# Performance work log

Hardware: AMD Instinct MI355X
Metric: run time of the kernel (lower is better)

## Reference

```python
"""Hybrid diffusion / flow-matching backbone over latent tokens with an un-noised context prefix.

DEPTH interleaved layers: even layers use a bidirectional HGRN2 gated linear recurrence
(state expansion, chunkwise form), odd layers use a short gated convolution mixer
(y = W_out(B * conv3(C * xin))). Every layer is followed by a squared-ReLU MLP. Pre-RMSNorm
with adaLN shift/scale/gate from SiLU(c) for latent tokens and SiLU(c_ctx) for context tokens.
Context tokens pass through the same weights and read only context; latent recurrent scans
start from the final context state of their direction.

Inputs: x (B, SEQ, D), c (B, D), ctx (B, CTX_LEN, D), c_ctx (D,), per-layer weights.
Output: latent stream (B, SEQ, D) after a final RMSNorm.
"""
import jax, jax.numpy as jnp
from jax import lax

D_MODEL = 1024
BATCH = 4
SEQ = 8192
DEPTH = 4

GRID_W = 64
CTX_LEN = 256
N_MIXERS = 2
HGRN_HEAD_DIM = 128
HGRN_HEADS = D_MODEL // HGRN_HEAD_DIM
CHUNK = 64
CONV_WIDTH = 3
D_FF = 4 * D_MODEL
N_REC_LAYERS = (DEPTH + N_MIXERS - 1) // N_MIXERS
N_CONV_LAYERS = DEPTH // N_MIXERS
EPS = 1e-6


def _rmsnorm(x, gain):
    x32 = x.astype(jnp.float32)
    y = x32 * lax.rsqrt(jnp.mean(x32 * x32, axis=-1, keepdims=True) + EPS)
    return (y * gain.astype(jnp.float32)).astype(x.dtype)


def _modulate(h, shift, scale):
    return h * (1 + scale) + shift


def _mlp(h, w1, w2):
    return jnp.square(jax.nn.relu(h @ w1)) @ w2


def _heads(t):
    return t.reshape(*t.shape[:-1], HGRN_HEADS, HGRN_HEAD_DIM).astype(jnp.float32)


def _to_chunks(t):
    b, l, h, e = t.shape
    return t.reshape(b, l // CHUNK, CHUNK, h, e).transpose(1, 0, 3, 2, 4)


def _gla_chunkwise(q, k, v, g, s0):
    '''S_t = diag(exp(g_t)) S_{t-1} + k_t^T v_t ; o_t = q_t S_t.
    q, k, g: (B, L, H, K); v: (B, L, H, V); s0: (B, H, K, V). Returns o (B, L, H, V), S_L.'''
    bsz, l, h, _ = q.shape
    lower = jnp.tril(jnp.ones((CHUNK, CHUNK), dtype=bool))

    def step(s, blk):
        qb, kb, vb, gb = blk
        cum = jnp.cumsum(gb, axis=2)
        ref = cum[:, :, CHUNK // 2 - 1:CHUNK // 2]
        last = cum[:, :, -1:]
        o_inter = jnp.einsum('bhck,bhkv->bhcv', qb * jnp.exp(cum), s)
        scores = jnp.einsum('bhck,bhsk->bhcs', qb * jnp.exp(cum - ref), kb * jnp.exp(ref - cum))
        scores = jnp.where(lower, scores, 0.0)
        o_intra = jnp.einsum('bhcs,bhsv->bhcv', scores, vb)
        s_new = jnp.exp(last[:, :, 0, :, None]) * s + jnp.einsum(
            'bhsk,bhsv->bhkv', kb * jnp.exp(last - cum), vb)
        return s_new, o_inter + o_intra

    s_fin, o = lax.scan(step, s0, (_to_chunks(q), _to_chunks(k), _to_chunks(v), _to_chunks(g)))
    o = o.transpose(1, 0, 3, 2, 4).reshape(bsz, l, h, v.shape[-1])
    return o, s_fin


def _gla_final_state(k, v, g):
    cum = jnp.cumsum(g, axis=1)
    return jnp.einsum('blhk,blhv->bhkv', k * jnp.exp(cum[:, -1:] - cum), v)


def _flip(t, direction):
    return jnp.flip(t, axis=1) if direction == 1 else t


def _hgrn2_inputs(h, w_in, lb, with_query):
    n_parts = 5 if with_query else 3
    parts = jnp.split(h @ w_in[:, :n_parts * D_MODEL], n_parts, axis=-1)
    v = _heads(parts[2])
    dirs = []
    for d in range(2):
        lb_d = lb[d].reshape(HGRN_HEADS, HGRN_HEAD_DIM)
        f = lb_d + (1.0 - lb_d) * jax.nn.sigmoid(_heads(parts[d]))
        dirs.append((1.0 - f, jnp.log(f)))
    if with_query:
        return v, dirs, jax.nn.silu(_heads(parts[3])), parts[4]
    return v, dirs, None, None


def _hgrn2_readout(o, gate, gnorm, w_out, dtype):
    o = o * lax.rsqrt(jnp.mean(o * o, axis=-1, keepdims=True) + EPS)
    o = o * gnorm.astype(jnp.float32).reshape(HGRN_HEADS, HGRN_HEAD_DIM) * jax.nn.silu(_heads(gate))
    return o.reshape(*o.shape[:-2], D_MODEL).astype(dtype) @ w_out


def _hgrn2_mixer(h, hc, w_in, lb, gnorm, w_out, ctx_out):
    '''Bidirectional HGRN2. h: latent (B, L, D); hc: context (B, CTX_LEN, D).
    Each direction: context scan from zero, latent scan from that direction's final context state.'''
    v, dirs, q, gate = _hgrn2_inputs(h, w_in, lb, True)
    vc, dirs_c, qc, gate_c = _hgrn2_inputs(hc, w_in, lb, ctx_out)
    bsz = h.shape[0]
    o_dirs, oc_dirs = [], []
    for d in range(2):
        k, g = dirs[d]
        kc, gc = dirs_c[d]
        if ctx_out:
            s0 = jnp.zeros((bsz, HGRN_HEADS, HGRN_HEAD_DIM, HGRN_HEAD_DIM), jnp.float32)
            oc_d, s_ctx = _gla_chunkwise(_flip(qc, d), _flip(kc, d), _flip(vc, d), _flip(gc, d), s0)
            oc_dirs.append(_flip(oc_d, d))
        else:
            s_ctx = _gla_final_state(_flip(kc, d), _flip(vc, d), _flip(gc, d))
        o_d, _ = _gla_chunkwise(_flip(q, d), _flip(k, d), _flip(v, d), _flip(g, d), s_ctx)
        o_dirs.append(_flip(o_d, d))
    y = _hgrn2_readout(o_dirs[0] + o_dirs[1], gate, gnorm, w_out, h.dtype)
    yc = _hgrn2_readout(oc_dirs[0] + oc_dirs[1], gate_c, gnorm, w_out, hc.dtype) if ctx_out else None
    return y, yc


def _dwconv(z, w, b, axis):
    n = z.shape[axis]
    half = CONV_WIDTH // 2
    pad = [(0, 0)] * z.ndim
    pad[axis] = (half, half)
    zp = jnp.pad(z, pad)
    y = b
    for tap in range(CONV_WIDTH):
        y = y + w[tap] * lax.slice_in_dim(zp, tap, tap + n, axis=axis)
    return y


def _shortconv_mixer(h, w_in, w, b, w_out, axis):
    gate_b, gate_c, xin = jnp.split(h @ w_in, 3, axis=-1)
    return (gate_b * _dwconv(gate_c * xin, w, b, axis)) @ w_out


def setup_inputs(seed: int = 0) -> dict:
    key = jax.random.key(seed)
    ks = jax.random.split(key, 19)
    nrm = jax.random.normal
    f32 = jnp.float32
    d = D_MODEL
    return {
        'x': nrm(ks[0], (BATCH, SEQ, d), f32),
        'c': nrm(ks[1], (BATCH, d), f32),
        'ctx': nrm(ks[2], (BATCH, CTX_LEN, d), f32),
        'c_ctx': nrm(ks[3], (d,), f32),
        'ada_w': nrm(ks[4], (DEPTH, d, 6 * d), f32) * (0.5 * d ** -0.5),
        'ada_b': 0.02 * nrm(ks[5], (DEPTH, 6 * d), f32),
        'norm1': 1.0 + 0.02 * nrm(ks[6], (DEPTH, d), f32),
        'norm2': 1.0 + 0.02 * nrm(ks[7], (DEPTH, d), f32),
        'norm_f': 1.0 + 0.02 * nrm(ks[8], (d,), f32),
        'mlp_w1': nrm(ks[9], (DEPTH, d, D_FF), f32) * d ** -0.5,
        'mlp_w2': nrm(ks[10], (DEPTH, D_FF, d), f32) * D_FF ** -0.5,
        'hgrn_w_in': nrm(ks[11], (N_REC_LAYERS, d, 5 * d), f32) * d ** -0.5,
        'hgrn_lb': nrm(ks[12], (2, N_REC_LAYERS, d), f32),
        'hgrn_gnorm': 1.0 + 0.02 * nrm(ks[13], (N_REC_LAYERS, d), f32),
        'hgrn_w_out': nrm(ks[14], (N_REC_LAYERS, d, d), f32) * d ** -0.5,
        'conv_w_in': nrm(ks[15], (N_CONV_LAYERS, d, 3 * d), f32) * d ** -0.5,
        'conv_w': nrm(ks[16], (N_CONV_LAYERS, CONV_WIDTH, d), f32) * CONV_WIDTH ** -0.5,
        'conv_b': 0.02 * nrm(ks[17], (N_CONV_LAYERS, d), f32),
        'conv_w_out': nrm(ks[18], (N_CONV_LAYERS, d, d), f32) * d ** -0.5,
    }


def reference(x, c, ctx, c_ctx, ada_w, ada_b, norm1, norm2, norm_f, mlp_w1, mlp_w2,
              hgrn_w_in, hgrn_lb, hgrn_gnorm, hgrn_w_out, conv_w_in, conv_w, conv_b, conv_w_out):
    bsz, seq, _ = x.shape
    rows = seq // GRID_W
    lb_p = jax.nn.softmax(hgrn_lb.astype(jnp.float32), axis=1)
    lower_bounds = jnp.cumsum(lb_p, axis=1) - lb_p[:, :1]
    silu_c = jax.nn.silu(c)
    silu_cc = jax.nn.silu(c_ctx)
    last_rec = ((DEPTH - 1) // N_MIXERS) * N_MIXERS
    x_ctx = ctx
    for i in range(DEPTH):
        j = i // N_MIXERS
        recurrent = i % N_MIXERS == 0
        ctx_live = i < last_rec
        sh1, sc1, g1, sh2, sc2, g2 = jnp.split((silu_c @ ada_w[i] + ada_b[i])[:, None, :], 6, axis=-1)
        h = _modulate(_rmsnorm(x, norm1[i]), sh1, sc1)
        if ctx_live or recurrent:
            csh1, csc1, cg1, csh2, csc2, cg2 = jnp.split(silu_cc @ ada_w[i] + ada_b[i], 6)
            hc = _modulate(_rmsnorm(x_ctx, norm1[i]), csh1, csc1)
        if recurrent:
            y, yc = _hgrn2_mixer(h, hc, hgrn_w_in[j], lower_bounds[:, j], hgrn_gnorm[j],
                                 hgrn_w_out[j], ctx_live)
        else:
            axis = 2 if j % 2 == 0 else 1
            y = _shortconv_mixer(h.reshape(bsz, rows, GRID_W, D_MODEL), conv_w_in[j], conv_w[j],
                                 conv_b[j], conv_w_out[j], axis).reshape(bsz, seq, D_MODEL)
            yc = _shortconv_mixer(hc, conv_w_in[j], conv_w[j], conv_b[j], conv_w_out[j], 1) if ctx_live else None
        x = x + g1 * y
        x = x + g2 * _mlp(_modulate(_rmsnorm(x, norm2[i]), sh2, sc2), mlp_w1[i], mlp_w2[i])
        if ctx_live:
            x_ctx = x_ctx + cg1 * yc
            x_ctx = x_ctx + cg2 * _mlp(_modulate(_rmsnorm(x_ctx, norm2[i]), csh2, csc2), mlp_w1[i], mlp_w2[i])
    return _rmsnorm(x, norm_f)
```

## Files before the change

### kernel.hip

```cpp
#include <hip/hip_runtime.h>
#include <hip/hip_cooperative_groups.h>
#include <cstdio>
namespace cg = cooperative_groups;

#define LAS __attribute__((address_space(3)))
typedef unsigned short bf16_t;
typedef short bf16x8 __attribute__((ext_vector_type(8)));
typedef float f32x4 __attribute__((ext_vector_type(4)));
typedef unsigned u32x4 __attribute__((ext_vector_type(4)));
typedef unsigned u32x2 __attribute__((ext_vector_type(2)));

constexpr int DM = 1024, NB = 4, SEQ = 8192, CTXL = 256, DFF = 4096;
constexpr int ML = NB * SEQ;
constexpr int MC = NB * CTXL;
constexpr int MT = ML + MC;
constexpr float EPS = 1e-6f;

constexpr size_t WS_X = 0;
constexpr size_t WS_Z = WS_X + (size_t)MT * DM * 4;
constexpr size_t WS_WIN = WS_Z + (size_t)MT * 5120 * 2;
constexpr size_t WS_WOUT = WS_WIN + (size_t)5120 * 1024 * 2;
constexpr size_t WS_W1 = WS_WOUT + (size_t)1024 * 1024 * 2;
constexpr size_t WS_W2 = WS_W1 + (size_t)4096 * 1024 * 2;
constexpr size_t WS_DB = WS_W2 + (size_t)4096 * 1024 * 2;
constexpr size_t WS_MOD = WS_DB + (size_t)2048 * 128 * 4;
constexpr size_t WS_LB = WS_MOD + (size_t)4 * 5 * 6144 * 4;
constexpr size_t WS_BAR = WS_LB + (size_t)2 * 2 * 1024 * 4;
constexpr size_t WS_END = WS_BAR + (size_t)3456 * 4;

constexpr int LDS_MAIN = 131072;
constexpr int LDS_BYTES = LDS_MAIN + 16;

struct Params { const float* in[19]; float* out; unsigned char* ws; };

__device__ __forceinline__ float bf2f(bf16_t b) { return __uint_as_float(((unsigned)b) << 16); }
__device__ __forceinline__ bf16_t f2bf(float f) { unsigned u = __float_as_uint(f); u += 0x7FFFu + ((u >> 16) & 1u); return (bf16_t)(u >> 16); }
__device__ __forceinline__ unsigned pk2(float lo, float hi) { return (unsigned)f2bf(lo) | ((unsigned)f2bf(hi) << 16); }
__device__ __forceinline__ float sigmoidf_(float z) { return 1.0f / (1.0f + __expf(-z)); }
__device__ __forceinline__ float siluf_(float z) { return z / (1.0f + __expf(-z)); }

namespace pg8 {
constexpr int BM = 256, BK = 64, HALF = 128, HTB = HALF * BK * 2, NXCD = 8, WGM = 8;
__device__ __forceinline__ int lds_byte(int r, int c) { const int st = (r >> 4) * 2 + (c >> 5), rr = r & 15, cc = c & 31, ob = rr * 64 + cc * 2; return st * 1024 + (ob ^ (((ob >> 9) & 1) << 5)); }
__device__ __forceinline__ void stage_rc(int b, int& R, int& C) { const int st = b / 1024, sb = b % 1024, swz = sb ^ (((sb >> 9) & 1) << 5); R = (st >> 1) * 16 + swz / 64; C = (st & 1) * 32 + (swz % 64) / 2; }
__device__ __forceinline__ int perm32(int rho) { const int n = rho >> 4, i = rho & 15; return 8 * (i >> 2) + 4 * n + (i & 3); }

struct Unit { int pm, pn; };
struct Gemm { const bf16_t* A; const bf16_t* Bt; int M, N, K, lda; };

struct StaticOrder {
    int nM, nN, nwg, G, c;
    __device__ void init(int M, int N, int G_, int c_) { nM = M / BM; nN = N / BM; nwg = nM * nN; G = G_; c = c_; }
    __device__ bool next(int i, Unit& u) const {
        const long L = (long)i * G + c; if (L >= nwg) return false;
        int wgid = (int)L; { const int q = nwg / NXCD, r = nwg % NXCD, xcd = wgid % NXCD, off = wgid / NXCD; wgid = (xcd < r ? xcd * (q + 1) : r * (q + 1) + (xcd - r) * q) + off; }
        const int nig = WGM * nN, gid = wgid / nig, fm = gid * WGM, gsz = (nM - fm) < WGM ? (nM - fm) : WGM;
        u.pm = fm + ((wgid % nig) % gsz); u.pn = (wgid % nig) / gsz; return true;
    }
};

template <class Epi>
__device__ __forceinline__ void gemm_phase(LAS unsigned char* lds, const Gemm g, const StaticOrder& S, const Epi& E) {
    int tid_ = threadIdx.x; asm volatile("" : "+v"(tid_));
    const int tid = tid_, wid = __builtin_amdgcn_readfirstlane(tid >> 6), lane = tid & 63, wr = wid >> 2, wc = wid & 3, fr = lane & 15, fq = lane >> 4;
    const int K = g.K, nt = K / BK, lda = g.lda;
    unsigned voffA[2], voffB[2];
#pragma unroll
    for (int i = 0; i < 2; ++i) { int R, C; stage_rc(tid * 16 + i * 8192, R, C); const int Rb = Epi::PERM ? ((R & ~31) + perm32(R & 31)) : R;
        voffA[i] = (unsigned)(R * lda + C) * 2u; voffB[i] = (unsigned)(Rb * K + C) * 2u; }
    const size_t kstep = (size_t)(BK * 2);
    const size_t hstepA = (size_t)HALF * lda * 2, hstepB = (size_t)HALF * K * 2;
    const size_t tstepA = 2 * hstepA, tstepB = 2 * hstepB;
    const unsigned ldsw = (unsigned)wid * 1024u;
    const int aoff = lds_byte(wr * 64 + fr, fq * 8), boff = lds_byte(wc * 32 + fr, fq * 8);
#define PG8_SA(b, h) (((b) * 2 + (h)) * HTB)
#define PG8_SB(b, h) ((4 + (b) * 2 + (h)) * HTB)
#define PG8_STAGE(bufoff, gbase, voff) do { _Pragma("unroll") for (int _i = 0; _i < 2; ++_i) \
        __builtin_amdgcn_global_load_lds((const unsigned*)((const char*)(gbase) + (voff)[_i]), (LAS unsigned*)(lds + (bufoff) + ldsw + _i * 8192), 16, 0, 0); } while (0)
#define PG8_LDA(dst, b, h) do { _Pragma("unroll") for (int m = 0; m < 4; ++m) _Pragma("unroll") for (int k = 0; k < 2; ++k) dst[m][k] = *(const LAS bf16x8*)(lds + PG8_SA(b, h) + aoff + m * 2048 + k * 1024); } while (0)
#define PG8_LDB(dst, b, h) do { _Pragma("unroll") for (int n = 0; n < 2; ++n) _Pragma("unroll") for (int k = 0; k < 2; ++k) dst[n][k] = *(const LAS bf16x8*)(lds + PG8_SB(b, h) + boff + n * 2048 + k * 1024); } while (0)
#define PG8_MMA(ai, bj, At, Bt) do { __builtin_amdgcn_s_setprio(1); _Pragma("unroll") for (int m = 0; m < 4; ++m) _Pragma("unroll") for (int n = 0; n < 2; ++n) _Pragma("unroll") for (int k = 0; k < 2; ++k) \
        acc[ai][bj][m][n] = __builtin_amdgcn_mfma_f32_16x16x32_bf16(Bt[n][k], At[m][k], acc[ai][bj][m][n], 0, 0, 0); __builtin_amdgcn_s_setprio(0); } while (0)
#define PG8_WAIT_V(n) asm volatile("s_waitcnt vmcnt(" #n ")" ::: "memory")
#define PG8_WAIT_L(n) asm volatile("s_waitcnt lgkmcnt(" #n ")" ::: "memory")
#define PG8_BAR __builtin_amdgcn_s_barrier()
#define PG8_SCHED __builtin_amdgcn_sched_barrier(0)
    Unit cur, nxt; int ui = 0;
    if (!S.next(0, cur)) return;
    f32x4 acc[2][2][4][2];
#pragma unroll
    for (int a = 0; a < 2; ++a)
#pragma unroll
        for (int b = 0; b < 2; ++b)
// ... 258 lines not shown
        if (it < t0) cvt_tile(win, Nin, 1024, Win_t, it >> 4, it & 15, rec ? 0 : 1, T);
        else if (it < t1) { const int q = it - t0; cvt_tile(wout, 1024, 1024, Wout_t, q >> 4, q & 15, 0, T); }
        else if (it < t2) { const int q = it - t1; cvt_tile(w1, 4096, 1024, W1_t, q >> 4, q & 15, 0, T); }
        else { const int q = it - t2; cvt_tile(w2, 1024, 4096, W2_t, q >> 6, q & 63, 0, T); }
    }
}

__device__ __forceinline__ void phase_norm(const float* srcL, const float* srcC, int M, const float* gain, const float* mod, int shoff, int scoff, bf16_t* HA) {
    int tid_ = threadIdx.x; asm volatile("" : "+v"(tid_));
    const int lane = tid_ & 63, gw = blockIdx.x * 8 + (tid_ >> 6), nw = gridDim.x * 8;
    for (int r = gw; r < M; r += nw) {
        const float* xr = r < ML ? srcL + (size_t)r * DM : srcC + (size_t)(r - ML) * DM;
        const int bb = r < ML ? (r >> 13) : 4;
        const float* mp = mod + (size_t)bb * 6144;
        f32x4 v[4]; float ss = 0.f;
#pragma unroll
        for (int i = 0; i < 4; ++i) { v[i] = *(const f32x4*)(xr + i * 256 + lane * 4); ss += v[i][0] * v[i][0] + v[i][1] * v[i][1] + v[i][2] * v[i][2] + v[i][3] * v[i][3]; }
#pragma unroll
        for (int o = 32; o >= 1; o >>= 1) ss += __shfl_xor(ss, o);
        const float rstd = rsqrtf(ss * (1.0f / DM) + EPS);
#pragma unroll
        for (int i = 0; i < 4; ++i) {
            const int col = i * 256 + lane * 4;
            const f32x4 g = *(const f32x4*)(gain + col), sc = *(const f32x4*)(mp + scoff + col), sh = *(const f32x4*)(mp + shoff + col);
            float h[4];
#pragma unroll
            for (int q = 0; q < 4; ++q) h[q] = (v[i][q] * rstd * g[q]) * (1.0f + sc[q]) + sh[q];
            u32x2 w; w.x = pk2(h[0], h[1]); w.y = pk2(h[2], h[3]);
            *(u32x2*)(HA + (size_t)r * DM + col) = w;
        }
    }
}
__device__ __forceinline__ void phase_final(const float* X, const float* gain, float* out) {
    int tid_ = threadIdx.x; asm volatile("" : "+v"(tid_));
    const int lane = tid_ & 63, gw = blockIdx.x * 8 + (tid_ >> 6), nw = gridDim.x * 8;
    for (int r = gw; r < ML; r += nw) {
        const float* xr = X + (size_t)r * DM;
        f32x4 v[4]; float ss = 0.f;
#pragma unroll
        for (int i = 0; i < 4; ++i) { v[i] = *(const f32x4*)(xr + i * 256 + lane * 4); ss += v[i][0] * v[i][0] + v[i][1] * v[i][1] + v[i][2] * v[i][2] + v[i][3] * v[i][3]; }
#pragma unroll
        for (int o = 32; o >= 1; o >>= 1) ss += __shfl_xor(ss, o);
        const float rstd = rsqrtf(ss * (1.0f / DM) + EPS);
#pragma unroll
        for (int i = 0; i < 4; ++i) {
            const int col = i * 256 + lane * 4;
            const f32x4 g = *(const f32x4*)(gain + col);
            *(f32x4*)(out + (size_t)r * DM + col) = v[i] * rstd * g;
        }
    }
}

__device__ __forceinline__ void phase_conv(const bf16_t* Z, const float* cw, const float* cb, int axis_rows, int M, bf16_t* HA) {
    int tid_ = threadIdx.x; asm volatile("" : "+v"(tid_));
    const int gt = blockIdx.x * 512 + tid_, nth = gridDim.x * 512;
    for (int it = gt; it < M * 128; it += nth) {
        const int r = it >> 7, c8 = (it & 127) * 8;
        int dlt; bool hasp, hasn;
        if (r < ML) {
            const int t = r & (SEQ - 1);
            if (axis_rows) { dlt = 64; const int gr = t >> 6; hasp = gr > 0; hasn = gr < 127; }
            else { dlt = 1; const int gc = t & 63; hasp = gc > 0; hasn = gc < 63; }
        } else { dlt = 1; const int t = (r - ML) & (CTXL - 1); hasp = t > 0; hasn = t < CTXL - 1; }
        const bf16_t* up = Z + (size_t)r * 2048 + 1024 + c8;
        const u32x4 uc = *(const u32x4*)up;
        u32x4 upv = (u32x4){0u, 0u, 0u, 0u}, unv = (u32x4){0u, 0u, 0u, 0u};
        if (hasp) upv = *(const u32x4*)(up - (size_t)dlt * 2048);
        if (hasn) unv = *(const u32x4*)(up + (size_t)dlt * 2048);
        const u32x4 gb = *(const u32x4*)(Z + (size_t)r * 2048 + c8);
        float o[8];
#pragma unroll
        for (int q = 0; q < 8; ++q) {
            const unsigned sh = (q & 1) * 16;
            const float u0 = __uint_as_float(((upv[q >> 1] >> sh) & 0xFFFFu) << 16), u1 = __uint_as_float(((uc[q >> 1] >> sh) & 0xFFFFu) << 16), u2 = __uint_as_float(((unv[q >> 1] >> sh) & 0xFFFFu) << 16);
            const float g = __uint_as_float(((gb[q >> 1] >> sh) & 0xFFFFu) << 16);
            const int ch = c8 + q;
            o[q] = g * (cb[ch] + cw[ch] * u0 + cw[1024 + ch] * u1 + cw[2048 + ch] * u2);
        }
        u32x4 w; w.x = pk2(o[0], o[1]); w.y = pk2(o[2], o[3]); w.z = pk2(o[4], o[5]); w.w = pk2(o[6], o[7]);
        *(u32x4*)(HA + (size_t)r * DM + c8) = w;
    }
}

constexpr int G_QT = 0, G_KT = 17408, G_KTT = 34816, G_VTT = 53248, G_PP = 71680, G_STT = 80896, G_TOT = 115712, G_SSQ = 117760;
constexpr int PQ = 136, PT = 72;

__device__ __forceinline__ f32x4 mfma16(bf16x8 a, bf16x8 b, f32x4 c) { return __builtin_amdgcn_mfma_f32_16x16x32_bf16(a, b, c, 0, 0, 0); }

template <bool OUT, int D>
__device__ __forceinline__ void gla_chunk(LAS unsigned char* lds, bf16_t* Z, int row0  , int h, f32x4 (&S)[8], float& lastsum, const float* gnorm) {
    int tid_ = threadIdx.x; asm volatile("" : "+v"(tid_));
    const int tid = tid_, lane = tid & 63, w = __builtin_amdgcn_readfirstlane(tid >> 6);
    const int col = tid & 127, tq = tid >> 7;
    const int l15 = lane & 15, lq = lane >> 4;
    LAS bf16_t* QT = (LAS bf16_t*)(lds + G_QT); LAS bf16_t* KT = (LAS bf16_t*)(lds + G_KT); LAS bf16_t* KTT = (LAS bf16_t*)(lds + G_KTT);
    LAS bf16_t* VTT = (LAS bf16_t*)(lds + G_VTT); LAS bf16_t* PP = (LAS bf16_t*)(lds + G_PP); LAS bf16_t* STT = (LAS bf16_t*)(lds + G_STT);
    LAS float* TOT = (LAS float*)(lds + G_TOT); LAS float* SSQ = (LAS float*)(lds + G_SSQ);
    float g[16], q[16], v[16], c[16];
    {
        const bf16_t* zr = Z + (size_t)(row0 + tq * 16) * 5120 + h * 128 + col;
#pragma unroll
        for (int i = 0; i < 16; ++i) {
            g[i] = bf2f(zr[(size_t)i * 5120 + D * 1024]);
            v[i] = bf2f(zr[(size_t)i * 5120 + 2048]);
            if (OUT) q[i] = bf2f(zr[(size_t)i * 5120 + 3072]); else q[i] = 0.f;
        }
    }
    if (D == 0) { c[0] = g[0];
#pragma unroll
        for (int i = 1; i < 16; ++i) c[i] = c[i - 1] + g[i];
        TOT[tq * 128 + col] = c[15];
    } else { c[15] = g[15];
#pragma unroll
        for (int i = 14; i >= 0; --i) c[i] = c[i + 1] + g[i];
        TOT[tq * 128 + col] = c[0];
    }
    __syncthreads();
    {
        const float t0 = TOT[col], t1 = TOT[128 + col], t2 = TOT[256 + col], t3 = TOT[384 + col];
        float ref, pre;
        if (D == 0) { ref = t0 + t1; pre = (tq > 0 ? t0 : 0.f) + (tq > 1 ? t1 : 0.f) + (tq > 2 ? t2 : 0.f); }
        else { ref = t2 + t3; pre = (tq < 3 ? t3 : 0.f) + (tq < 2 ? t2 : 0.f) + (tq < 1 ? t1 : 0.f); }
        if (tq == 0) lastsum += (t0 + t1) + (t2 + t3);
        float kt[16];
#pragma unroll
        for (int i = 0; i < 16; ++i) {
            const float cum = pre + c[i];
            const float kk = 1.0f - __expf(g[i]);
            kt[i] = kk * __expf(ref - cum);
            const int t = tq * 16 + i;
            if (OUT) { QT[t * PQ + col] = f2bf(q[i] * __expf(cum - ref)); KT[t * PQ + col] = f2bf(kt[i]); }
        }
        u32x4 a, b;
        a.x = pk2(kt[0], kt[1]); a.y = pk2(kt[2], kt[3]); a.z = pk2(kt[4], kt[5]); a.w = pk2(kt[6], kt[7]);
        b.x = pk2(kt[8], kt[9]); b.y = pk2(kt[10], kt[11]); b.z = pk2(kt[12], kt[13]); b.w = pk2(kt[14], kt[15]);
        *(LAS u32x4*)(KTT + col * PT + tq * 16) = a; *(LAS u32x4*)(KTT + col * PT + tq * 16 + 8) = b;
        a.x = pk2(v[0], v[1]); a.y = pk2(v[2], v[3]); a.z = pk2(v[4], v[5]); a.w = pk2(v[6], v[7]);
        b.x = pk2(v[8], v[9]); b.y = pk2(v[10], v[11]); b.z = pk2(v[12], v[13]); b.w = pk2(v[14], v[15]);
        *(LAS u32x4*)(VTT + col * PT + tq * 16) = a; *(LAS u32x4*)(VTT + col * PT + tq * 16 + 8) = b;
    }
    float el[4];
    {
        float er[4];
#pragma unroll
        for (int j = 0; j < 4; ++j) {
            const int kidx = 16 * w + lq * 4 + j;
            const float a0 = TOT[kidx], a1 = TOT[128 + kidx], a2 = TOT[256 + kidx], a3 = TOT[384 + kidx];
            const float refk = (D == 0) ? (a0 + a1) : (a2 + a3), lrk = (D == 0) ? (a2 + a3) : (a0 + a1);
            er[j] = __expf(refk); el[j] = __expf(lrk);
        }
#pragma unroll
        for (int vt = 0; vt < 8; ++vt) {
#pragma unroll
            for (int j = 0; j < 4; ++j) S[vt][j] *= er[j];
            if (OUT) { u32x2 wv; wv.x = pk2(S[vt][0], S[vt][1]); wv.y = pk2(S[vt][2], S[vt][3]);
                *(LAS u32x2*)(STT + (16 * vt + l15) * PQ + 16 * w + lq * 4) = wv; }
        }
    }
    __syncthreads();
    if (OUT) {
        const int st = w >> 1, ct0 = (w & 1) * 2;
#pragma unroll
        for (int i = 0; i < 2; ++i) {
            const int ct = ct0 + i;
            f32x4 a = (f32x4){0.f, 0.f, 0.f, 0.f};
            const bool zero = (D == 0) ? (st > ct) : (st < ct);
            if (!zero) {
#pragma unroll
                for (int ks = 0; ks < 4; ++ks) {
                    const bf16x8 fa = *(const LAS bf16x8*)(KT + (16 * st + l15) * PQ + ks * 32 + lq * 8);
                    const bf16x8 fb = *(const LAS bf16x8*)(QT + (16 * ct + l15) * PQ + ks * 32 + lq * 8);
                    a = mfma16(fa, fb, a);
                }
                const int cc = 16 * ct + l15;
#pragma unroll
                for (int j = 0; j < 4; ++j) { const int ss = 16 * st + lq * 4 + j; const bool keep = (D == 0) ? (ss <= cc) : (ss >= cc); a[j] = keep ? a[j] : 0.f; }
            }
            u32x2 wv; wv.x = pk2(a[0], a[1]); wv.y = pk2(a[2], a[3]);
            *(LAS u32x2*)(PP + (16 * ct + l15) * PT + 16 * st + lq * 4) = wv;
        }
    }
    {
        bf16x8 fa[2];
#pragma unroll
        for (int ks = 0; ks < 2; ++ks) fa[ks] = *(const LAS bf16x8*)(KTT + (16 * w + l15) * PT + ks * 32 + lq * 8);
#pragma unroll
        for (int vt = 0; vt < 8; ++vt) {
#pragma unroll
            for (int ks = 0; ks < 2; ++ks) {
                const bf16x8 fb = *(const LAS bf16x8*)(VTT + (16 * vt + l15) * PT + ks * 32 + lq * 8);
                S[vt] = mfma16(fa[ks], fb, S[vt]);
            }
#pragma unroll
            for (int j = 0; j < 4; ++j) S[vt][j] *= el[j];
        }
    }
    if (OUT) {
        __syncthreads();
        const int rt = w & 3, vh = (w >> 2) * 4;
        f32x4 o[4];
#pragma unroll
        for (int i = 0; i < 4; ++i) o[i] = (f32x4){0.f, 0.f, 0.f, 0.f};
#pragma unroll
        for (int ks = 0; ks < 2; ++ks) {
            const bf16x8 fa = *(const LAS bf16x8*)(PP + (16 * rt + l15) * PT + ks * 32 + lq * 8);
#pragma unroll
            for (int i = 0; i < 4; ++i) { const bf16x8 fb = *(const LAS bf16x8*)(VTT + (16 * (vh + i) + l15) * PT + ks * 32 + lq * 8); o[i] = mfma16(fa, fb, o[i]); }
        }
#pragma unroll
        for (int ks = 0; ks < 4; ++ks) {
            const bf16x8 fa = *(const LAS bf16x8*)(QT + (16 * rt + l15) * PQ + ks * 32 + lq * 8);
#pragma unroll
            for (int i = 0; i < 4; ++i) { const bf16x8 fb = *(const LAS bf16x8*)(STT + (16 * (vh + i) + l15) * PQ + ks * 32 + lq * 8); o[i] = mfma16(fa, fb, o[i]); }
        }
        bf16_t* zo = Z + (size_t)(row0 + 16 * rt + lq * 4) * 5120 + h * 128 + 16 * vh + l15;
        if (D == 0) {
#pragma unroll
            for (int j = 0; j < 4; ++j)
#pragma unroll
                for (int i = 0; i < 4; ++i) zo[(size_t)j * 5120 + 16 * i] = f2bf(o[i][j]);
        } else {
            __builtin_amdgcn_fence(__ATOMIC_ACQUIRE, "agent");
            float sq[4];
#pragma unroll
            for (int j = 0; j < 4; ++j) { sq[j] = 0.f;
#pragma unroll
                for (int i = 0; i < 4; ++i) { o[i][j] += bf2f(zo[(size_t)j * 5120 + 16 * i]); sq[j] += o[i][j] * o[i][j]; } }
#pragma unroll
            for (int j = 0; j < 4; ++j) { sq[j] += __shfl_xor(sq[j], 1); sq[j] += __shfl_xor(sq[j], 2); sq[j] += __shfl_xor(sq[j], 4); sq[j] += __shfl_xor(sq[j], 8); }
            if (l15 == 0) {
#pragma unroll
                for (int j = 0; j < 4; ++j) SSQ[(w >> 2) * 64 + 16 * rt + lq * 4 + j] = sq[j];
            }
            __syncthreads();
#pragma unroll
            for (int j = 0; j < 4; ++j) {
                const int cidx = 16 * rt + lq * 4 + j;
                const float rstd = rsqrtf((SSQ[cidx] + SSQ[64 + cidx]) * (1.0f / 128.0f) + EPS);
#pragma unroll
                for (int i = 0; i < 4; ++i) {
                    const float gt = bf2f(zo[(size_t)j * 5120 + 4096 + 16 * i]);
                    const float gn = gnorm[h * 128 + 16 * (vh + i) + l15];
                    zo[(size_t)j * 5120 + 1024 + 16 * i] = f2bf(o[i][j] * rstd * gn * gt);
                }
            }
        }
    }
}

__device__ __forceinline__ int sc_rowbase(int b, int jsc) { return jsc == 0 ? ML + b * CTXL : b * SEQ + (jsc - 1) * 256; }

__device__ __forceinline__ void phase_gla1(LAS unsigned char* lds, bf16_t* Z, float* Sbuf, float* Dbuf) {
    int tid_ = threadIdx.x; asm volatile("" : "+v"(tid_));
    const int tid = tid_, lane = tid & 63, w = __builtin_amdgcn_readfirstlane(tid >> 6);
    for (int task = blockIdx.x; task < 2048; task += gridDim.x) {
        const int bhd = task >> 5, p = task & 31, b = bhd >> 4, h = (bhd >> 1) & 7, d = bhd & 1;
        const int jsc = (p == 0) ? 0 : (d == 0 ? p : 33 - p);
        const int rb = sc_rowbase(b, jsc);
        f32x4 S[8];
#pragma unroll
        for (int vt = 0; vt < 8; ++vt) S[vt] = (f32x4){0.f, 0.f, 0.f, 0.f};
        float lastsum = 0.f;
        if (d == 0) { for (int ci = 0; ci < 4; ++ci) gla_chunk<false, 0>(lds, Z, rb + ci * 64, h, S, lastsum, nullptr); }
        else { for (int ci = 3; ci >= 0; --ci) gla_chunk<false, 1>(lds, Z, rb + ci * 64, h, S, lastsum, nullptr); }
        float* sp = Sbuf + (size_t)task * 16384;
#pragma unroll
        for (int vt = 0; vt < 8; ++vt)
#pragma unroll
            for (int j = 0; j < 4; ++j) sp[((w * 8 + vt) * 4 + j) * 64 + lane] = S[vt][j];
        if (tid < 128) Dbuf[(size_t)task * 128 + tid] = __expf(lastsum);
        __syncthreads();
    }
}
__device__ __forceinline__ void phase_gla2(float* Sbuf, const float* Dbuf) {
    int tid_ = threadIdx.x; asm volatile("" : "+v"(tid_));
    const int gt = blockIdx.x * 512 + tid_, nth = gridDim.x * 512;
    for (int idx = gt; idx < 64 * 4096; idx += nth) {
        const int bhd = idx >> 12, e4 = idx & 4095, e = e4 * 4;
        const int k = 16 * (e >> 11) + ((e & 63) >> 4) * 4 + ((e >> 6) & 3);
        f32x4 s = (f32x4){0.f, 0.f, 0.f, 0.f};
        f32x4* sp = (f32x4*)(Sbuf + (size_t)bhd * 32 * 16384) + e4;
        const float* dp = Dbuf + (size_t)bhd * 32 * 128 + k;
#pragma unroll 8
        for (int p = 0; p < 32; ++p) { const float dd = dp[p * 128]; const f32x4 a = sp[(size_t)p * 4096]; s = s * dd + a; sp[(size_t)p * 4096] = s; }
    }
}
__device__ __forceinline__ void phase_gla3(LAS unsigned char* lds, bf16_t* Z, const float* Sbuf, const float* gnorm, int with_ctx) {
    int tid_ = threadIdx.x; asm volatile("" : "+v"(tid_));
    const int tid = tid_, lane = tid & 63, w = __builtin_amdgcn_readfirstlane(tid >> 6);
    const int jlo = with_ctx ? 0 : 1, nj = 33 - jlo;
    for (int task = blockIdx.x; task < 32 * nj; task += gridDim.x) {
        const int bh = task / nj, jsc = jlo + task % nj, b = bh >> 3, h = bh & 7;
        const int rb = sc_rowbase(b, jsc);
        float dummy = 0.f;
#pragma unroll 1
        for (int d = 0; d < 2; ++d) {
            const int p = (jsc == 0) ? 0 : (d == 0 ? jsc : 33 - jsc);
            f32x4 S[8];
            if (p == 0) {
#pragma unroll
                for (int vt = 0; vt < 8; ++vt) S[vt] = (f32x4){0.f, 0.f, 0.f, 0.f};
            } else {
                const float* sp = Sbuf + ((size_t)((bh * 2 + d) * 32 + (p - 1))) * 16384;
#pragma unroll
                for (int vt = 0; vt < 8; ++vt)
#pragma unroll
                    for (int j = 0; j < 4; ++j) S[vt][j] = sp[((w * 8 + vt) * 4 + j) * 64 + lane];
            }
            if (d == 0) { for (int ci = 0; ci < 4; ++ci) gla_chunk<true, 0>(lds, Z, rb + ci * 64, h, S, dummy, gnorm); }
            else { for (int ci = 3; ci >= 0; --ci) gla_chunk<true, 1>(lds, Z, rb + ci * 64, h, S, dummy, gnorm); }
            __syncthreads();
        }
    }
}


#define XB_TMO      128
#define XB_XCNT(j)  (256  + 64 * (j))
#define XB_XSUB(j)  (1280 + 64 * (j))
#define XB_XGEN(j)  (2304 + 64 * (j))
#define XB_TOP      3328
#define XB_TOPGEN   3392
#define XCD_BAR_WORDS 3456
#define XB_SPIN_CAP (1u << 22)
__device__ __forceinline__ unsigned xb_ld(unsigned* p)              { return __hip_atomic_load(p, __ATOMIC_RELAXED, __HIP_MEMORY_SCOPE_AGENT); }
__device__ __forceinline__ unsigned xb_add(unsigned* p, unsigned v) { return __hip_atomic_fetch_add(p, v, __ATOMIC_RELAXED, __HIP_MEMORY_SCOPE_AGENT); }
__device__ __forceinline__ unsigned xb_xcc_id() { return (unsigned)__builtin_amdgcn_s_getreg((3 << 11) | 20) & 0xFu; }
#define XB_SPIN(cond, bar) do { unsigned _sp = 0; while (cond) { __builtin_amdgcn_s_sleep(1); \
    if ((++_sp & 255u) == 0u) { if (xb_ld(&(bar)[XB_TMO])) break; if (_sp > XB_SPIN_CAP) { atomicAdd(&(bar)[XB_TMO], 1u); break; } } } } while (0)
struct XcdBarrier { unsigned* bar; unsigned x; volatile LAS unsigned* st; };
__device__ __forceinline__ XcdBarrier xcd_barrier_post(unsigned* bar, volatile LAS unsigned* st) {
    XcdBarrier b; b.bar = bar; b.x = xb_xcc_id(); b.st = st;
    if (threadIdx.x == 0) (void)xb_add(&bar[XB_XCNT(b.x)], 1u);
    return b;
}
__device__ __forceinline__ void xcd_barrier_complete(unsigned* bar, unsigned x, unsigned& nloc, unsigned& nx) {
    const unsigned G = gridDim.x * gridDim.y * gridDim.z;
    unsigned sum, cnt, mine, sp = 0u;
    for (;;) {
        sum = 0u; cnt = 0u; mine = 0u;
#pragma unroll
        for (unsigned j = 0; j < 16; ++j) { const unsigned c = xb_ld(&bar[XB_XCNT(j)]); sum += c; cnt += (c > 0u) ? 1u : 0u; mine = (j == x) ? c : mine; }
        if (sum == G) break;
        __builtin_amdgcn_s_sleep(1);
        if ((++sp & 255u) == 0u) { if (xb_ld(&bar[XB_TMO])) break; if (sp > XB_SPIN_CAP) { atomicAdd(&bar[XB_TMO], 1u); break; } }
    }
    nloc = mine > 0u ? mine : 1u; nx = cnt > 0u ? cnt : 1u;
}
__device__ __forceinline__ void xcd_barrier(const XcdBarrier& b) {
    asm volatile("s_waitcnt vmcnt(0)" ::: "memory");
    __syncthreads();
    if (threadIdx.x == 0) {
        unsigned* bar = b.bar;
        __builtin_amdgcn_s_waitcnt(0);
        unsigned nloc = b.st[0], nx = b.st[1];
        if (nloc == 0u) { xcd_barrier_complete(bar, b.x, nloc, nx); b.st[0] = nloc; b.st[1] = nx; }
        const unsigned old = xb_add(&bar[XB_XSUB(b.x)], 1u);
        const unsigned gen = old / nloc;
        if (old + 1u == (gen + 1u) * nloc) {
            __builtin_amdgcn_fence(__ATOMIC_RELEASE, "agent");
            asm volatile("s_waitcnt vmcnt(0)" ::: "memory");
            const unsigned og = xb_add(&bar[XB_TOP], 1u);
            const unsigned tg = og / nx;
            if (og + 1u == (tg + 1u) * nx) xb_add(&bar[XB_TOPGEN], 1u);
            else XB_SPIN(xb_ld(&bar[XB_TOPGEN]) == tg, bar);
            __builtin_amdgcn_fence(__ATOMIC_ACQUIRE, "agent");
            xb_add(&bar[XB_XGEN(b.x)], 1u);
            asm volatile("s_waitcnt vmcnt(0)" ::: "memory");
        } else {
            XB_SPIN(xb_ld(&bar[XB_XGEN(b.x)]) == gen, bar);
            __builtin_amdgcn_fence(__ATOMIC_ACQUIRE, "agent");
            asm volatile("s_waitcnt vmcnt(0)" ::: "memory");
        }
    }
    __syncthreads();
}

__global__ void __launch_bounds__(512, 2) mega_fwd(Params p) {
    extern __shared__ __attribute__((aligned(16))) unsigned char lds_raw[];
    LAS unsigned char* lds = (LAS unsigned char*)lds_raw;
    cg::grid_group grid = cg::this_grid();
    unsigned char* ws = p.ws;
    float* X = (float*)(ws + WS_X); bf16_t* Z = (bf16_t*)(ws + WS_Z);
    bf16_t* Win_t = (bf16_t*)(ws + WS_WIN); bf16_t* Wout_t = (bf16_t*)(ws + WS_WOUT); bf16_t* W1_t = (bf16_t*)(ws + WS_W1); bf16_t* W2_t = (bf16_t*)(ws + WS_W2);
    float* Dbuf = (float*)(ws + WS_DB); float* mods = (float*)(ws + WS_MOD); float* lbv = (float*)(ws + WS_LB);
    bf16_t* HA = (bf16_t*)p.out;
    float* Sbuf = p.out;
    const int G = gridDim.x, bx = blockIdx.x;

    volatile LAS unsigned* xst = (volatile LAS unsigned*)(lds + LDS_MAIN);
    if (threadIdx.x == 0) { xst[0] = 0u; xst[1] = 0u; }
    __syncthreads();
    const XcdBarrier xbar = xcd_barrier_post((unsigned*)(ws + WS_BAR), xst);
    phase_ada(p, lds, mods, lbv);
    grid.sync();
// ... 75 lines not shown
```

Before: 6.753 ms.

## Prefetch next GLA chunk into registers and remap threads for packed loads

```diff
diff --git a/kernel.hip b/kernel.hip
--- a/kernel.hip
+++ b/kernel.hip
@@ -9,6 +9,7 @@
 typedef float f32x4 __attribute__((ext_vector_type(4)));
 typedef unsigned u32x4 __attribute__((ext_vector_type(4)));
 typedef unsigned u32x2 __attribute__((ext_vector_type(2)));
+typedef float f32x2 __attribute__((ext_vector_type(2)));
 
 constexpr int DM = 1024, NB = 4, SEQ = 8192, CTXL = 256, DFF = 4096;
 constexpr int ML = NB * SEQ;
@@ -433,73 +434,98 @@
     }
 }
 
-constexpr int G_QT = 0, G_KT = 17408, G_KTT = 34816, G_VTT = 53248, G_PP = 71680, G_STT = 80896, G_TOT = 115712, G_SSQ = 117760;
+constexpr int G_QT = 0, G_KT = 17408, G_KTT = 34816, G_VTT = 53248, G_PP = 71680, G_STT = 80896, G_TOT = 115712, G_SSQ = 119808;
 constexpr int PQ = 136, PT = 72;
 
 __device__ __forceinline__ f32x4 mfma16(bf16x8 a, bf16x8 b, f32x4 c) { return __builtin_amdgcn_mfma_f32_16x16x32_bf16(a, b, c, 0, 0, 0); }
+#define LBAR() do { asm volatile("s_waitcnt lgkmcnt(0)" ::: "memory"); __builtin_amdgcn_s_barrier(); asm volatile("" ::: "memory"); } while (0)
+__device__ __forceinline__ float bflo(unsigned u) { return __uint_as_float(u << 16); }
+__device__ __forceinline__ float bfhi(unsigned u) { return __uint_as_float(u & 0xFFFF0000u); }
+
+struct GlaPF { unsigned g[8], v[8], q[8]; };
+template <bool OUT>
+__device__ __forceinline__ void gla_prefetch(GlaPF& pf, const bf16_t* Z, int row0, int gcol  , int h, int tid) {
+    const bf16_t* zr = Z + (size_t)(row0 + (tid >> 6) * 8) * 5120 + h * 128 + 2 * (tid & 63);
+#pragma unroll
+    for (int i = 0; i < 8; ++i) {
+        pf.g[i] = *(const unsigned*)(zr + (size_t)i * 5120 + gcol);
+        pf.v[i] = *(const unsigned*)(zr + (size_t)i * 5120 + 2048);
+        if (OUT) pf.q[i] = *(const unsigned*)(zr + (size_t)i * 5120 + 3072);
+    }
+}
 
 template <bool OUT, int D>
-__device__ __forceinline__ void gla_chunk(LAS unsigned char* lds, bf16_t* Z, int row0  , int h, f32x4 (&S)[8], float& lastsum, const float* gnorm) {
+__device__ __forceinline__ void gla_chunk(LAS unsigned char* lds, bf16_t* Z, int row0, int h, f32x4 (&S)[8], float (&lastsum)[2], const float* gnorm,
+                                          GlaPF& pf, bool has_next, int nrow0, int ngcol, int nh) {
     int tid_ = threadIdx.x; asm volatile("" : "+v"(tid_));
     const int tid = tid_, lane = tid & 63, w = __builtin_amdgcn_readfirstlane(tid >> 6);
-    const int col = tid & 127, tq = tid >> 7;
+    const int cp = lane, tg = w;
     const int l15 = lane & 15, lq = lane >> 4;
     LAS bf16_t* QT = (LAS bf16_t*)(lds + G_QT); LAS bf16_t* KT = (LAS bf16_t*)(lds + G_KT); LAS bf16_t* KTT = (LAS bf16_t*)(lds + G_KTT);
     LAS bf16_t* VTT = (LAS bf16_t*)(lds + G_VTT); LAS bf16_t* PP = (LAS bf16_t*)(lds + G_PP); LAS bf16_t* STT = (LAS bf16_t*)(lds + G_STT);
     LAS float* TOT = (LAS float*)(lds + G_TOT); LAS float* SSQ = (LAS float*)(lds + G_SSQ);
-    float g[16], q[16], v[16], c[16];
+    float g0[8], g1[8], c0[8], c1[8];
+#pragma unroll
+    for (int i = 0; i < 8; ++i) { g0[i] = bflo(pf.g[i]); g1[i] = bfhi(pf.g[i]); }
+    if (D == 0) { c0[0] = g0[0]; c1[0] = g1[0];
+#pragma unroll
+        for (int i = 1; i < 8; ++i) { c0[i] = c0[i - 1] + g0[i]; c1[i] = c1[i - 1] + g1[i]; }
+        *(LAS f32x2*)(TOT + tg * 128 + 2 * cp) = (f32x2){c0[7], c1[7]};
+    } else { c0[7] = g0[7]; c1[7] = g1[7];
+#pragma unroll
+        for (int i = 6; i >= 0; --i) { c0[i] = c0[i + 1] + g0[i]; c1[i] = c1[i + 1] + g1[i]; }
+        *(LAS f32x2*)(TOT + tg * 128 + 2 * cp) = (f32x2){c0[0], c1[0]};
+    }
+    LBAR();
     {
-        const bf16_t* zr = Z + (size_t)(row0 + tq * 16) * 5120 + h * 128 + col;
-#pragma unroll
-        for (int i = 0; i < 16; ++i) {
-            g[i] = bf2f(zr[(size_t)i * 5120 + D * 1024]);
-            v[i] = bf2f(zr[(size_t)i * 5120 + 2048]);
-            if (OUT) q[i] = bf2f(zr[(size_t)i * 5120 + 3072]); else q[i] = 0.f;
-        }
-    }
-    if (D == 0) { c[0] = g[0];
-#pragma unroll
-        for (int i = 1; i < 16; ++i) c[i] = c[i - 1] + g[i];
-        TOT[tq * 128 + col] = c[15];
-    } else { c[15] = g[15];
-#pragma unroll
-        for (int i = 14; i >= 0; --i) c[i] = c[i + 1] + g[i];
-        TOT[tq * 128 + col] = c[0];
-    }
-    __syncthreads();
-    {
-        const float t0 = TOT[col], t1 = TOT[128 + col], t2 = TOT[256 + col], t3 = TOT[384 + col];
-        float ref, pre;
-        if (D == 0) { ref = t0 + t1; pre = (tq > 0 ? t0 : 0.f) + (tq > 1 ? t1 : 0.f) + (tq > 2 ? t2 : 0.f); }
-        else { ref = t2 + t3; pre = (tq < 3 ? t3 : 0.f) + (tq < 2 ? t2 : 0.f) + (tq < 1 ? t1 : 0.f); }
-        if (tq == 0) lastsum += (t0 + t1) + (t2 + t3);
-        float kt[16];
-#pragma unroll
-        for (int i = 0; i < 16; ++i) {
-            const float cum = pre + c[i];
-            const float kk = 1.0f - __expf(g[i]);
-            kt[i] = kk * __expf(ref - cum);
-            const int t = tq * 16 + i;
-            if (OUT) { QT[t * PQ + col] = f2bf(q[i] * __expf(cum - ref)); KT[t * PQ + col] = f2bf(kt[i]); }
-        }
-        u32x4 a, b;
-        a.x = pk2(kt[0], kt[1]); a.y = pk2(kt[2], kt[3]); a.z = pk2(kt[4], kt[5]); a.w = pk2(kt[6], kt[7]);
-        b.x = pk2(kt[8], kt[9]); b.y = pk2(kt[10], kt[11]); b.z = pk2(kt[12], kt[13]); b.w = pk2(kt[14], kt[15]);
-        *(LAS u32x4*)(KTT + col * PT + tq * 16) = a; *(LAS u32x4*)(KTT + col * PT + tq * 16 + 8) = b;
-        a.x = pk2(v[0], v[1]); a.y = pk2(v[2], v[3]); a.z = pk2(v[4], v[5]); a.w = pk2(v[6], v[7]);
-        b.x = pk2(v[8], v[9]); b.y = pk2(v[10], v[11]); b.z = pk2(v[12], v[13]); b.w = pk2(v[14], v[15]);
-        *(LAS u32x4*)(VTT + col * PT + tq * 16) = a; *(LAS u32x4*)(VTT + col * PT + tq * 16 + 8) = b;
+        float pre0 = 0.f, pre1 = 0.f, ref0 = 0.f, ref1 = 0.f, all0 = 0.f, all1 = 0.f;
+#pragma unroll
+        for (int t = 0; t < 8; ++t) {
+            const f32x2 tv = *(const LAS f32x2*)(TOT + t * 128 + 2 * cp);
+            all0 += tv.x; all1 += tv.y;
+            const bool inref = (D == 0) ? (t < 4) : (t >= 4);
+            if (inref) { ref0 += tv.x; ref1 += tv.y; }
+            const bool inpre = (D == 0) ? (t < tg) : (t > tg);
+            pre0 += inpre ? tv.x : 0.f; pre1 += inpre ? tv.y : 0.f;
+        }
+        if (tg == 0) { lastsum[0] += all0; lastsum[1] += all1; }
+        unsigned kp0[4], kp1[4], vp0[4], vp1[4];
+#pragma unroll
+        for (int i = 0; i < 8; i += 2) {
+            float k0[2], k1[2];
+#pragma unroll
+            for (int u = 0; u < 2; ++u) {
+                const int ii = i + u;
+                const float cum0 = pre0 + c0[ii], cum1 = pre1 + c1[ii];
+                k0[u] = (1.0f - __expf(g0[ii])) * __expf(ref0 - cum0);
+                k1[u] = (1.0f - __expf(g1[ii])) * __expf(ref1 - cum1);
+                const int t = tg * 8 + ii;
+                if (OUT) {
+                    const float q0 = bflo(pf.q[ii]) * __expf(cum0 - ref0), q1 = bfhi(pf.q[ii]) * __expf(cum1 - ref1);
+                    *(LAS unsigned*)(QT + t * PQ + 2 * cp) = pk2(q0, q1);
+                    *(LAS unsigned*)(KT + t * PQ + 2 * cp) = pk2(k0[u], k1[u]);
+                }
+            }
+            kp0[i >> 1] = pk2(k0[0], k0[1]); kp1[i >> 1] = pk2(k1[0], k1[1]);
+            vp0[i >> 1] = (pf.v[i] & 0xFFFFu) | (pf.v[i + 1] << 16); vp1[i >> 1] = (pf.v[i] >> 16) | (pf.v[i + 1] & 0xFFFF0000u);
+        }
+        *(LAS u32x4*)(KTT + (2 * cp) * PT + tg * 8) = (u32x4){kp0[0], kp0[1], kp0[2], kp0[3]};
+        *(LAS u32x4*)(KTT + (2 * cp + 1) * PT + tg * 8) = (u32x4){kp1[0], kp1[1], kp1[2], kp1[3]};
+        *(LAS u32x4*)(VTT + (2 * cp) * PT + tg * 8) = (u32x4){vp0[0], vp0[1], vp0[2], vp0[3]};
+        *(LAS u32x4*)(VTT + (2 * cp + 1) * PT + tg * 8) = (u32x4){vp1[0], vp1[1], vp1[2], vp1[3]};
     }
     float el[4];
     {
+        f32x4 rs = (f32x4){0.f, 0.f, 0.f, 0.f}, ls = (f32x4){0.f, 0.f, 0.f, 0.f};
+#pragma unroll
+        for (int t = 0; t < 8; ++t) {
+            const f32x4 tv = *(const LAS f32x4*)(TOT + t * 128 + 16 * w + lq * 4);
+            const bool inref = (D == 0) ? (t < 4) : (t >= 4);
+            if (inref) rs += tv; else ls += tv;
+        }
         float er[4];
 #pragma unroll
-        for (int j = 0; j < 4; ++j) {
-            const int kidx = 16 * w + lq * 4 + j;
-            const float a0 = TOT[kidx], a1 = TOT[128 + kidx], a2 = TOT[256 + kidx], a3 = TOT[384 + kidx];
-            const float refk = (D == 0) ? (a0 + a1) : (a2 + a3), lrk = (D == 0) ? (a2 + a3) : (a0 + a1);
-            er[j] = __expf(refk); el[j] = __expf(lrk);
-        }
+        for (int j = 0; j < 4; ++j) { er[j] = __expf(rs[j]); el[j] = __expf(ls[j]); }
 #pragma unroll
         for (int vt = 0; vt < 8; ++vt) {
 #pragma unroll
@@ -508,7 +534,15 @@
                 *(LAS u32x2*)(STT + (16 * vt + l15) * PQ + 16 * w + lq * 4) = wv; }
         }
     }
-    __syncthreads();
+    if (has_next) gla_prefetch<OUT>(pf, Z, nrow0, ngcol, nh, tid);
+    const int rt = w & 3, vh = (w >> 2) * 4;
+    bf16_t* zo = Z + (size_t)(row0 + 16 * rt + l15) * 5120 + h * 128 + 16 * vh + 4 * lq;
+    u32x2 ofw[4], gat[4];
+    if (OUT && D == 1) {
+#pragma unroll
+        for (int i = 0; i < 4; ++i) { ofw[i] = *(const u32x2*)(zo + 16 * i); gat[i] = *(const u32x2*)(zo + 4096 + 16 * i); }
+    }
+    LBAR();
     if (OUT) {
         const int st = w >> 1, ct0 = (w & 1) * 2;
 #pragma unroll
@@ -547,53 +581,43 @@
         }
     }
     if (OUT) {
-        __syncthreads();
-        const int rt = w & 3, vh = (w >> 2) * 4;
+        LBAR();
         f32x4 o[4];
 #pragma unroll
         for (int i = 0; i < 4; ++i) o[i] = (f32x4){0.f, 0.f, 0.f, 0.f};
 #pragma unroll
         for (int ks = 0; ks < 2; ++ks) {
-            const bf16x8 fa = *(const LAS bf16x8*)(PP + (16 * rt + l15) * PT + ks * 32 + lq * 8);
-#pragma unroll
-            for (int i = 0; i < 4; ++i) { const bf16x8 fb = *(const LAS bf16x8*)(VTT + (16 * (vh + i) + l15) * PT + ks * 32 + lq * 8); o[i] = mfma16(fa, fb, o[i]); }
+            const bf16x8 fb = *(const LAS bf16x8*)(PP + (16 * rt + l15) * PT + ks * 32 + lq * 8);
+#pragma unroll
+            for (int i = 0; i < 4; ++i) { const bf16x8 fa = *(const LAS bf16x8*)(VTT + (16 * (vh + i) + l15) * PT + ks * 32 + lq * 8); o[i] = mfma16(fa, fb, o[i]); }
         }
 #pragma unroll
         for (int ks = 0; ks < 4; ++ks) {
-            const bf16x8 fa = *(const LAS bf16x8*)(QT + (16 * rt + l15) * PQ + ks * 32 + lq * 8);
-#pragma unroll
-            for (int i = 0; i < 4; ++i) { const bf16x8 fb = *(const LAS bf16x8*)(STT + (16 * (vh + i) + l15) * PQ + ks * 32 + lq * 8); o[i] = mfma16(fa, fb, o[i]); }
-        }
-        bf16_t* zo = Z + (size_t)(row0 + 16 * rt + lq * 4) * 5120 + h * 128 + 16 * vh + l15;
+            const bf16x8 fb = *(const LAS bf16x8*)(QT + (16 * rt + l15) * PQ + ks * 32 + lq * 8);
+#pragma unroll
+            for (int i = 0; i < 4; ++i) { const bf16x8 fa = *(const LAS bf16x8*)(STT + (16 * (vh + i) + l15) * PQ + ks * 32 + lq * 8); o[i] = mfma16(fa, fb, o[i]); }
+        }
         if (D == 0) {
 #pragma unroll
-            for (int j = 0; j < 4; ++j)
-#pragma unroll
-                for (int i = 0; i < 4; ++i) zo[(size_t)j * 5120 + 16 * i] = f2bf(o[i][j]);
+            for (int i = 0; i < 4; ++i) { u32x2 wv; wv.x = pk2(o[i][0], o[i][1]); wv.y = pk2(o[i][2], o[i][3]); *(u32x2*)(zo + 16 * i) = wv; }
         } else {
-            __builtin_amdgcn_fence(__ATOMIC_ACQUIRE, "agent");
-            float sq[4];
-#pragma unroll
-            for (int j = 0; j < 4; ++j) { sq[j] = 0.f;
-#pragma unroll
-                for (int i = 0; i < 4; ++i) { o[i][j] += bf2f(zo[(size_t)j * 5120 + 16 * i]); sq[j] += o[i][j] * o[i][j]; } }
-#pragma unroll
-            for (int j = 0; j < 4; ++j) { sq[j] += __shfl_xor(sq[j], 1); sq[j] += __shfl_xor(sq[j], 2); sq[j] += __shfl_xor(sq[j], 4); sq[j] += __shfl_xor(sq[j], 8); }
-            if (l15 == 0) {
-#pragma unroll
-                for (int j = 0; j < 4; ++j) SSQ[(w >> 2) * 64 + 16 * rt + lq * 4 + j] = sq[j];
-            }
-            __syncthreads();
-#pragma unroll
-            for (int j = 0; j < 4; ++j) {
-                const int cidx = 16 * rt + lq * 4 + j;
-                const float rstd = rsqrtf((SSQ[cidx] + SSQ[64 + cidx]) * (1.0f / 128.0f) + EPS);
-#pragma unroll
-                for (int i = 0; i < 4; ++i) {
-                    const float gt = bf2f(zo[(size_t)j * 5120 + 4096 + 16 * i]);
-                    const float gn = gnorm[h * 128 + 16 * (vh + i) + l15];
-                    zo[(size_t)j * 5120 + 1024 + 16 * i] = f2bf(o[i][j] * rstd * gn * gt);
-                }
+            float sq = 0.f;
+#pragma unroll
+            for (int i = 0; i < 4; ++i) {
+                o[i][0] += bflo(ofw[i].x); o[i][1] += bfhi(ofw[i].x); o[i][2] += bflo(ofw[i].y); o[i][3] += bfhi(ofw[i].y);
+                sq += o[i][0] * o[i][0] + o[i][1] * o[i][1] + o[i][2] * o[i][2] + o[i][3] * o[i][3];
+            }
+            sq += __shfl_xor(sq, 16); sq += __shfl_xor(sq, 32);
+            if (lq == 0) SSQ[(w >> 2) * 64 + 16 * rt + l15] = sq;
+            LBAR();
+            const float rstd = rsqrtf((SSQ[16 * rt + l15] + SSQ[64 + 16 * rt + l15]) * (1.0f / 128.0f) + EPS);
+#pragma unroll
+            for (int i = 0; i < 4; ++i) {
+                const f32x4 gn = *(const f32x4*)(gnorm + h * 128 + 16 * (vh + i) + 4 * lq);
+                const float y0 = o[i][0] * rstd * gn[0] * bflo(gat[i].x), y1 = o[i][1] * rstd * gn[1] * bfhi(gat[i].x);
+                const float y2 = o[i][2] * rstd * gn[2] * bflo(gat[i].y), y3 = o[i][3] * rstd * gn[3] * bfhi(gat[i].y);
+                u32x2 wv; wv.x = pk2(y0, y1); wv.y = pk2(y2, y3);
+                *(u32x2*)(zo + 1024 + 16 * i) = wv;
             }
         }
     }
@@ -604,23 +628,39 @@
 __device__ __forceinline__ void phase_gla1(LAS unsigned char* lds, bf16_t* Z, float* Sbuf, float* Dbuf) {
     int tid_ = threadIdx.x; asm volatile("" : "+v"(tid_));
     const int tid = tid_, lane = tid & 63, w = __builtin_amdgcn_readfirstlane(tid >> 6);
-    for (int task = blockIdx.x; task < 2048; task += gridDim.x) {
+    GlaPF pf;
+    int task = blockIdx.x;
+    if (task < 2048) {
+        const int bhd = task >> 5, p = task & 31, b = bhd >> 4, h = (bhd >> 1) & 7, d = bhd & 1;
+        const int jsc = (p == 0) ? 0 : (d == 0 ? p : 33 - p);
+        gla_prefetch<false>(pf, Z, sc_rowbase(b, jsc) + (d ? 192 : 0), d * 1024, h, tid);
+    }
+    for (; task < 2048; task += gridDim.x) {
         const int bhd = task >> 5, p = task & 31, b = bhd >> 4, h = (bhd >> 1) & 7, d = bhd & 1;
         const int jsc = (p == 0) ? 0 : (d == 0 ? p : 33 - p);
         const int rb = sc_rowbase(b, jsc);
+        const int nt = task + gridDim.x; const bool hn = nt < 2048;
+        int nrow = 0, ngc = 0, nh = 0;
+        if (hn) { const int nbhd = nt >> 5, np = nt & 31, nb = nbhd >> 4, nd = nbhd & 1; nh = (nbhd >> 1) & 7;
+            const int nj = (np == 0) ? 0 : (nd == 0 ? np : 33 - np); nrow = sc_rowbase(nb, nj) + (nd ? 192 : 0); ngc = nd * 1024; }
         f32x4 S[8];
 #pragma unroll
         for (int vt = 0; vt < 8; ++vt) S[vt] = (f32x4){0.f, 0.f, 0.f, 0.f};
-        float lastsum = 0.f;
-        if (d == 0) { for (int ci = 0; ci < 4; ++ci) gla_chunk<false, 0>(lds, Z, rb + ci * 64, h, S, lastsum, nullptr); }
-        else { for (int ci = 3; ci >= 0; --ci) gla_chunk<false, 1>(lds, Z, rb + ci * 64, h, S, lastsum, nullptr); }
+        float lastsum[2] = {0.f, 0.f};
+        if (d == 0) {
+#pragma unroll 1
+            for (int ci = 0; ci < 4; ++ci) { const bool last = ci == 3; gla_chunk<false, 0>(lds, Z, rb + ci * 64, h, S, lastsum, nullptr, pf, last ? hn : true, last ? nrow : rb + (ci + 1) * 64, last ? ngc : 0, last ? nh : h); }
+        } else {
+#pragma unroll 1
+            for (int ci = 3; ci >= 0; --ci) { const bool last = ci == 0; gla_chunk<false, 1>(lds, Z, rb + ci * 64, h, S, lastsum, nullptr, pf, last ? hn : true, last ? nrow : rb + (ci - 1) * 64, last ? ngc : 1024, last ? nh : h); }
+        }
         float* sp = Sbuf + (size_t)task * 16384;
 #pragma unroll
         for (int vt = 0; vt < 8; ++vt)
 #pragma unroll
             for (int j = 0; j < 4; ++j) sp[((w * 8 + vt) * 4 + j) * 64 + lane] = S[vt][j];
-        if (tid < 128) Dbuf[(size_t)task * 128 + tid] = __expf(lastsum);
-        __syncthreads();
+        if (tid < 64) *(f32x2*)(Dbuf + (size_t)task * 128 + 2 * tid) = (f32x2){__expf(lastsum[0]), __expf(lastsum[1])};
+        LBAR();
     }
 }
 __device__ __forceinline__ void phase_gla2(float* Sbuf, const float* Dbuf) {
@@ -639,29 +679,53 @@
 __device__ __forceinline__ void phase_gla3(LAS unsigned char* lds, bf16_t* Z, const float* Sbuf, const float* gnorm, int with_ctx) {
     int tid_ = threadIdx.x; asm volatile("" : "+v"(tid_));
     const int tid = tid_, lane = tid & 63, w = __builtin_amdgcn_readfirstlane(tid >> 6);
-    const int jlo = with_ctx ? 0 : 1, nj = 33 - jlo;
-    for (int task = blockIdx.x; task < 32 * nj; task += gridDim.x) {
+    const int jlo = with_ctx ? 0 : 1, nj = 33 - jlo, ntask = 32 * nj;
+    GlaPF pf;
+    int task = blockIdx.x;
+    if (task < ntask) { const int bh = task / nj, jsc = jlo + task % nj; gla_prefetch<true>(pf, Z, sc_rowbase(bh >> 3, jsc), 0, bh & 7, tid); }
+    for (; task < ntask; task += gridDim.x) {
         const int bh = task / nj, jsc = jlo + task % nj, b = bh >> 3, h = bh & 7;
         const int rb = sc_rowbase(b, jsc);
-        float dummy = 0.f;
-#pragma unroll 1
-        for (int d = 0; d < 2; ++d) {
-            const int p = (jsc == 0) ? 0 : (d == 0 ? jsc : 33 - jsc);
-            f32x4 S[8];
+        const int nt = task + gridDim.x; const bool hn = nt < ntask;
+        int nrow = 0, nh = 0;
+        if (hn) { const int nbh = nt / nj, njsc = jlo + nt % nj; nrow = sc_rowbase(nbh >> 3, njsc); nh = nbh & 7; }
+        float dummy[2] = {0.f, 0.f};
+        f32x4 S[8];
+        {
+            const int p = jsc;
             if (p == 0) {
 #pragma unroll
                 for (int vt = 0; vt < 8; ++vt) S[vt] = (f32x4){0.f, 0.f, 0.f, 0.f};
             } else {
-                const float* sp = Sbuf + ((size_t)((bh * 2 + d) * 32 + (p - 1))) * 16384;
+                const float* sp = Sbuf + ((size_t)((bh * 2 + 0) * 32 + (p - 1))) * 16384;
 #pragma unroll
                 for (int vt = 0; vt < 8; ++vt)
 #pragma unroll
                     for (int j = 0; j < 4; ++j) S[vt][j] = sp[((w * 8 + vt) * 4 + j) * 64 + lane];
             }
-            if (d == 0) { for (int ci = 0; ci < 4; ++ci) gla_chunk<true, 0>(lds, Z, rb + ci * 64, h, S, dummy, gnorm); }
-            else { for (int ci = 3; ci >= 0; --ci) gla_chunk<true, 1>(lds, Z, rb + ci * 64, h, S, dummy, gnorm); }
-            __syncthreads();
-        }
+#pragma unroll 1
+            for (int ci = 0; ci < 4; ++ci) { const bool last = ci == 3; gla_chunk<true, 0>(lds, Z, rb + ci * 64, h, S, dummy, gnorm, pf, true, last ? rb + 192 : rb + (ci + 1) * 64, last ? 1024 : 0, h); }
+        }
+        {
+            const int p = (jsc == 0) ? 0 : 33 - jsc;
+            if (p == 0) {
+#pragma unroll
+                for (int vt = 0; vt < 8; ++vt) S[vt] = (f32x4){0.f, 0.f, 0.f, 0.f};
+            } else {
+                const float* sp = Sbuf + ((size_t)((bh * 2 + 1) * 32 + (p - 1))) * 16384;
+#pragma unroll
+                for (int vt = 0; vt < 8; ++vt)
+#pragma unroll
+                    for (int j = 0; j < 4; ++j) S[vt][j] = sp[((w * 8 + vt) * 4 + j) * 64 + lane];
+            }
+            asm volatile("s_waitcnt vmcnt(0)" ::: "memory");
+            __builtin_amdgcn_fence(__ATOMIC_ACQUIRE, "agent");
+            LBAR();
+#pragma unroll 1
+            for (int ci = 3; ci >= 0; --ci) { const bool last = ci == 0; gla_chunk<true, 1>(lds, Z, rb + ci * 64, h, S, dummy, gnorm, pf, last ? hn : true, last ? nrow : rb + (ci - 1) * 64, last ? 0 : 1024, last ? nh : h); }
+        }
+        asm volatile("s_waitcnt vmcnt(0)" ::: "memory");
+        LBAR();
     }
 }
 
```

Result: faster. 6.074 ms (-10.0%).
